# Kernel optimization log

Measured on AMD Instinct MI355X. Metric: run time of the kernel, lower is better.

The kernel has to match this reference:

```python
"""Hybrid bidirectional encoder layer (1 layer) with parallel head groups.

Inputs:
  x         (BATCH, SEQ, D_MODEL)   residual stream
  norm_w    (D_MODEL,)              pre-RMSNorm gain
  w_in      (D_MODEL, 4*CONV_WIDTH + 4*ATTN_WIDTH)  single combined input projection
  conv_w    (CONV_K, CONV_WIDTH)    depthwise centred width-3 convolution
  conv_b    (CONV_WIDTH,)           convolution bias
  q_norm_w  (HEAD_DIM,)             per-head query RMS gain (QK-norm)
  k_norm_w  (HEAD_DIM,)             per-head key RMS gain (QK-norm)
  rel_bias  (NUM_BUCKETS, ATTN_HEADS)  T5 relative-position bias table (shared by all layers)
  w_out     (MIX_WIDTH, D_MODEL)    single output projection over concatenated head groups
Output:
  (BATCH, SEQ, D_MODEL)
"""
import math
import jax, jax.numpy as jnp
from jax import lax

D_MODEL = 1024
BATCH = 2
SEQ = 16384
DEPTH = 1

MIX_WIDTH = D_MODEL
CONV_WIDTH = MIX_WIDTH // 2
ATTN_HEADS = 8
HEAD_DIM = (MIX_WIDTH - CONV_WIDTH) // ATTN_HEADS
ATTN_WIDTH = ATTN_HEADS * HEAD_DIM
CONV_K = 3
DILATED_CONFIGS = ((128, 1), (512, 4), (2048, 16))
Q_BLOCK = 128
NUM_BUCKETS = 32
MAX_DISTANCE = 1024
EPS = 1e-6
NEG = -1e30


def rmsnorm(x, w):
    xf = x.astype(jnp.float32)
    y = xf * lax.rsqrt(jnp.mean(xf * xf, axis=-1, keepdims=True) + EPS)
    return (y * w.astype(jnp.float32)).astype(x.dtype)


def t5_bucket(rel):
    """Bidirectional T5 bucket of rel = key_pos - query_pos (tokens), int32 -> int32 in [0, NUM_BUCKETS)."""
    half_b = NUM_BUCKETS // 2
    max_exact = half_b // 2
    ret = jnp.where(rel > 0, half_b, 0)
    n = jnp.abs(rel)
    nf = jnp.maximum(n, 1).astype(jnp.float32)
    large = max_exact + (jnp.log(nf / max_exact) / math.log(MAX_DISTANCE / max_exact)
                         * (half_b - max_exact)).astype(jnp.int32)
    large = jnp.minimum(large, half_b - 1)
    return ret + jnp.where(n < max_exact, n, large)


def dilated_window_attention(q, k, v, rel_bias, window, dilation):
    """Centred dilated sliding-window attention for one (window, dilation) pair.

    q, k, v: (b, s, nh, dh) (already QK-normed). Each query at i attends to i + dilation*j,
    j in [-window/(2*dilation), window/(2*dilation)]. Keys are gathered by stride: the
    sequence is split into `dilation` residue classes, each a contiguous sequence on which
    the pattern becomes a band of half-width `half`, swept in Q_BLOCK-query banded blocks.
    Returns output (b, s, nh, dh) float32 and log-sum-exp of the logits (b, s, nh).
    """
    b, s, nh, dh = q.shape
    half = window // (2 * dilation)
    length = s // dilation
    n_blk = -(-length // Q_BLOCK)
    padded = n_blk * Q_BLOCK
    kb_len = Q_BLOCK + 2 * half
    bd = b * dilation

    def to_residue(t):
        t = t.reshape(b, length, dilation, nh, dh)
        return t.transpose(0, 2, 3, 1, 4).reshape(bd, nh, length, dh)

    qr = jnp.pad(to_residue(q), ((0, 0), (0, 0), (0, padded - length), (0, 0)))
    qr = qr.reshape(bd, nh, n_blk, Q_BLOCK, dh)
    pad_kv = ((0, 0), (0, 0), (half, padded - length + half), (0, 0))
    kr = jnp.pad(to_residue(k), pad_kv)
    vr = jnp.pad(to_residue(v), pad_kv)

    key_idx = jnp.arange(n_blk)[:, None] * Q_BLOCK + jnp.arange(kb_len)[None, :]
    kblk = kr[:, :, key_idx]
    vblk = vr[:, :, key_idx]

    logits = jnp.einsum('bhnqd,bhnkd->bhnqk', qr, kblk,
                        preferred_element_type=jnp.float32) * (dh ** -0.5)

    rel = jnp.arange(kb_len)[None, :] - half - jnp.arange(Q_BLOCK)[:, None]
    band = jnp.abs(rel) <= half
    buckets = t5_bucket(jnp.clip(rel, -half, half) * dilation)
    bias = rel_bias[buckets].astype(jnp.float32).transpose(2, 0, 1)
    key_pos = key_idx - half
    key_ok = (key_pos >= 0) & (key_pos < length)
    mask = band[None, :, :] & key_ok[:, None, :]
    logits = jnp.where(mask[None, None], logits + bias[None, :, None], NEG)

    m = jnp.max(logits, axis=-1, keepdims=True)
    p = jnp.exp(logits - m)
    denom = jnp.sum(p, axis=-1, keepdims=True)
    o = jnp.einsum('bhnqk,bhnkd->bhnqd', p, vblk.astype(jnp.float32)) / denom
    lse = (m + jnp.log(denom))[..., 0]

    o = o.reshape(bd, nh, padded, dh)[:, :, :length]
    o = o.reshape(b, dilation, nh, length, dh).transpose(0, 3, 1, 2, 4).reshape(b, s, nh, dh)
    lse = lse.reshape(bd, nh, padded)[:, :, :length]
    lse = lse.reshape(b, dilation, nh, length).transpose(0, 3, 1, 2).reshape(b, s, nh)
    return o, lse


def short_gated_conv(u, gate_b, gate_c, conv_w, conv_b):
    """y = B * conv_w3(C * u), depthwise centred width-3 convolution. u: (b, s, CONV_WIDTH)."""
    pad = (CONV_K - 1) // 2
    z = lax.conv_general_dilated(gate_c * u, conv_w[:, None, :].astype(u.dtype),
                                 window_strides=(1,), padding=((pad, pad),),
                                 dimension_numbers=('NWC', 'WIO', 'NWC'),
                                 feature_group_count=CONV_WIDTH)
    return gate_b * (z + conv_b.astype(u.dtype))


def setup_inputs(seed: int = 0) -> dict:
    key = jax.random.key(seed)
    ks = jax.random.split(key, 9)
    proj_cols = 4 * CONV_WIDTH + 4 * ATTN_WIDTH
    x = jax.random.normal(ks[0], (BATCH, SEQ, D_MODEL), jnp.float32)
    norm_w = 1.0 + 0.05 * jax.random.normal(ks[1], (D_MODEL,), jnp.float32)
    w_in = jax.random.normal(ks[2], (D_MODEL, proj_cols), jnp.float32) * D_MODEL ** -0.5
    conv_w = jax.random.normal(ks[3], (CONV_K, CONV_WIDTH), jnp.float32) * CONV_K ** -0.5
    conv_b = 0.01 * jax.random.normal(ks[4], (CONV_WIDTH,), jnp.float32)
    q_norm_w = 1.0 + 0.05 * jax.random.normal(ks[5], (HEAD_DIM,), jnp.float32)
    k_norm_w = 1.0 + 0.05 * jax.random.normal(ks[6], (HEAD_DIM,), jnp.float32)
    rel_bias = 0.5 * jax.random.normal(ks[7], (NUM_BUCKETS, ATTN_HEADS), jnp.float32)
    w_out = jax.random.normal(ks[8], (MIX_WIDTH, D_MODEL), jnp.float32) * MIX_WIDTH ** -0.5
    return {"x": x, "norm_w": norm_w, "w_in": w_in, "conv_w": conv_w, "conv_b": conv_b,
            "q_norm_w": q_norm_w, "k_norm_w": k_norm_w, "rel_bias": rel_bias, "w_out": w_out}


def reference(x, norm_w, w_in, conv_w, conv_b, q_norm_w, k_norm_w, rel_bias, w_out):
    b, s, _ = x.shape
    for _layer in range(DEPTH):
        h = rmsnorm(x, norm_w)
        proj = jnp.einsum('bsd,de->bse', h, w_in)
        c, a = CONV_WIDTH, ATTN_WIDTH
        splits = [c, 2 * c, 3 * c, 4 * c, 4 * c + a, 4 * c + 2 * a, 4 * c + 3 * a]
        u, g_b, g_c, z_conv, q, k, v, z_attn = jnp.split(proj, splits, axis=-1)

        y_conv = short_gated_conv(u, g_b, g_c, conv_w, conv_b) * jax.nn.silu(z_conv)

        q = rmsnorm(q.reshape(b, s, ATTN_HEADS, HEAD_DIM), q_norm_w)
        k = rmsnorm(k.reshape(b, s, ATTN_HEADS, HEAD_DIM), k_norm_w)
        v = v.reshape(b, s, ATTN_HEADS, HEAD_DIM)
        outs, lses = [], []
        for window, dilation in DILATED_CONFIGS:
            o_i, lse_i = dilated_window_attention(q, k, v, rel_bias, window, dilation)
            outs.append(o_i)
            lses.append(lse_i)
        mix = jax.nn.softmax(jnp.stack(lses, axis=0), axis=0)
        o = jnp.einsum('gbsh,gbshd->bshd', mix, jnp.stack(outs, axis=0))
        y_attn = o.reshape(b, s, ATTN_WIDTH).astype(x.dtype) * jax.nn.silu(z_attn)

        y = jnp.concatenate([y_conv, y_attn], axis=-1)
        x = x + jnp.einsum('bse,ed->bsd', y, w_out)
    return x
```

## Files before the change

kernel.hip:

```cpp
#include <hip/hip_runtime.h>
#include <cstdio>
#include <cstdint>

#ifndef PROBE_PHASE
#define PROBE_PHASE -1
#endif
#ifndef STAGE
#define STAGE 4
#endif

namespace pg8 {
#define PG8_LAS __attribute__((address_space(3)))
typedef unsigned short bf16_t;
typedef short bf16x8 __attribute__((ext_vector_type(8)));
typedef float f32x4 __attribute__((ext_vector_type(4)));
typedef unsigned u32x4 __attribute__((ext_vector_type(4)));
typedef unsigned u32x2 __attribute__((ext_vector_type(2)));
constexpr int BM = 256, BK = 64, HALF = 128, HTB = HALF * BK * 2, STAGE_BYTES = 8 * HTB, NXCD = 8, WGM = 8;

__host__ __device__ __forceinline__ int lds_byte(int r, int c) { const int st = (r >> 4) * 2 + (c >> 5), rr = r & 15, cc = c & 31, ob = rr * 64 + cc * 2; return st * 1024 + (ob ^ (((ob >> 9) & 1) << 5)); }
__host__ __device__ __forceinline__ void stage_rc(int b, int& R, int& C) { const int st = b / 1024, sb = b % 1024, swz = sb ^ (((sb >> 9) & 1) << 5); R = (st >> 1) * 16 + swz / 64; C = (st & 1) * 32 + (swz % 64) / 2; }

struct Unit { int pm, pn; };
struct Gemm { const bf16_t* A; const bf16_t* Bt; int M, N, K; };
// ... 117 lines not shown
    }
    __device__ __forceinline__ void operator()(const f32x4 (&acc)[2][2][4][2], const Unit& u, int wr, int wc, int fr, int fq) const {
        const int row0 = u.pm * BM + wr * 64 + fr, col0 = u.pn * BM + wc * 32 + 4 * fq;
#pragma unroll
        for (int ai = 0; ai < 2; ++ai)
#pragma unroll
            for (int m = 0; m < 4; ++m) { const size_t off = (size_t)(row0 + ai * HALF + m * 16) * ldc + col0;
#pragma unroll
                for (int bj = 0; bj < 2; ++bj)
#pragma unroll
                    for (int n = 0; n < 2; ++n) *(f32x4*)(O + off + bj * HALF + n * 16) = acc[ai][bj][m][n]; }
    }
};

template <class Epi, class Sched, bool ALIGN_EPI = false, bool SP2 = false>
__device__ __forceinline__ void gemm_phase(PG8_LAS unsigned char* lds, const Gemm g, const Sched& S, const Epi& E) {
    const int tid = threadIdx.x, wid = __builtin_amdgcn_readfirstlane(tid >> 6), lane = tid & 63, wr = wid >> 2, wc = wid & 3, fr = lane & 15, fq = lane >> 4;
    const int K = g.K, nt = K / BK;
    unsigned voffA[2], voffB[2];
#pragma unroll
    for (int i = 0; i < 2; ++i) { int R, C; stage_rc(tid * 16 + i * 8192, R, C);
        voffA[i] = (unsigned)(R * K + C) * 2u; voffB[i] = (unsigned)(R * K + C) * 2u; }
    const size_t kstep = (size_t)(BK * 2);
    const size_t hstep = (size_t)HALF * K * 2;
    const size_t tstep = 2 * hstep;
    const unsigned ldsw = (unsigned)wid * 1024u;
    const int aoff = lds_byte(wr * 64 + fr, fq * 8), boff = lds_byte(wc * 32 + fr, fq * 8);
#define PG8_SA(b, h) (((b) * 2 + (h)) * HTB)
#define PG8_SB(b, h) ((4 + (b) * 2 + (h)) * HTB)
#define PG8_STAGE(bufoff, gbase, voff) do { _Pragma("unroll") for (int _i = 0; _i < 2; ++_i) \
        __builtin_amdgcn_global_load_lds((const unsigned*)((const char*)(gbase) + (voff)[_i]), (PG8_LAS unsigned*)(lds + (bufoff) + ldsw + _i * 8192), 16, 0, 0); } while (0)
#define PG8_LDA(dst, b, h) do { _Pragma("unroll") for (int m = 0; m < 4; ++m) _Pragma("unroll") for (int k = 0; k < 2; ++k) dst[m][k] = *(const PG8_LAS bf16x8*)(lds + PG8_SA(b, h) + aoff + m * 2048 + k * 1024); } while (0)
// ... 135 lines not shown
#undef PG8_STAGE
#undef PG8_LDA
#undef PG8_LDB
#undef PG8_MMA
#undef PG8_WAIT_V
#undef PG8_WAIT_L
#undef PG8_BAR
#undef PG8_SCHED
}
}

constexpr int D_MODEL = 1024, BATCH = 2, SEQ = 16384, M = BATCH * SEQ, NPROJ = 4096, AW = 512, NHEAD = 8;
constexpr int NWAVES = 8;
constexpr size_t MiB = 1u << 20;
constexpr size_t WS_CTL = 0, CTL_ZERO_BYTES = 32768;
constexpr size_t WS_TBG = 1 * MiB;
constexpr size_t WS_WIN = 2 * MiB;
constexpr size_t WS_WOUT = 10 * MiB;
constexpr size_t WS_LP4 = 12 * MiB, WS_LP16 = 13 * MiB;
constexpr size_t WS_XN = 16 * MiB;
constexpr size_t WS_SBT = 80 * MiB, WS_SBG = 82 * MiB;
constexpr size_t WS_Q = 144 * MiB, WS_K = 176 * MiB, WS_V = 208 * MiB, WS_ZG = 240 * MiB;
constexpr size_t WS_OP4 = 272 * MiB, WS_OP16 = 304 * MiB;
constexpr size_t WS_Y = 336 * MiB;
constexpr size_t WS_END = 400 * MiB;
constexpr int CW_BAR = 4096;

constexpr int RING_OFF = 0, RING_BYTES = 131072;
constexpr int LDSCTL_OFF = 146432, MISC_OFF = LDSCTL_OFF + 320;
constexpr int LDS_BYTES = 147456;
constexpr int XL_OFF = 131072;
static_assert(XL_OFF + 10752 <= LDSCTL_OFF, "LDS map");

#define GAS __attribute__((address_space(1)))
#define LAS __attribute__((address_space(3)))
typedef unsigned short bf16;
typedef unsigned v4u __attribute__((ext_vector_type(4)));
typedef float f32x4 __attribute__((ext_vector_type(4)));
typedef float f32x16 __attribute__((ext_vector_type(16)));
typedef short bf16x8 __attribute__((ext_vector_type(8)));
// ... 27 lines not shown
    return b;
}
__device__ __forceinline__ void xcd_barrier_complete(unsigned* bar, unsigned x, unsigned& nloc, unsigned& nx) {
    const unsigned G = gridDim.x * gridDim.y * gridDim.z;
    unsigned sum, cnt, mine, sp = 0u;
    for (;;) {
        sum = 0u; cnt = 0u; mine = 0u;
#pragma unroll
        for (unsigned j = 0; j < 16; ++j) { const unsigned c = xb_ld(&bar[XB_XCNT(j)]); sum += c; cnt += (c > 0u) ? 1u : 0u; mine = (j == x) ? c : mine; }
        if (sum == G) break;
        __builtin_amdgcn_s_sleep(1);
        if ((++sp & 255u) == 0u) { if (xb_ld(&bar[XB_TMO])) break; if (sp > XB_SPIN_CAP) { atomicAdd(&bar[XB_TMO], 1u); break; } }
    }
    nloc = mine > 0u ? mine : 1u; nx = cnt > 0u ? cnt : 1u;
}
__device__ __forceinline__ void xcd_barrier(const XcdBarrier& b) {
    asm volatile("s_waitcnt vmcnt(0)" ::: "memory");
    __syncthreads();
    if (threadIdx.x == 0) {
        unsigned* bar = b.bar;
        __builtin_amdgcn_s_waitcnt(0);
        unsigned nloc = b.st[0], nx = b.st[1];
        if (nloc == 0u) { xcd_barrier_complete(bar, b.x, nloc, nx); b.st[0] = nloc; b.st[1] = nx; }
        const unsigned old = xb_add(&bar[XB_XSUB(b.x)], 1u);
        const unsigned gen = old / nloc;
        if (old + 1u == (gen + 1u) * nloc) {
            __builtin_amdgcn_fence(__ATOMIC_RELEASE, "agent");
            asm volatile("s_waitcnt vmcnt(0)" ::: "memory");
            const unsigned og = xb_add(&bar[XB_TOP], 1u);
            const unsigned tg = og / nx;
            if (og + 1u == (tg + 1u) * nx) xb_add(&bar[XB_TOPGEN], 1u);
            else XB_SPIN(xb_ld(&bar[XB_TOPGEN]) == tg, bar);
            __builtin_amdgcn_fence(__ATOMIC_ACQUIRE, "agent");
            xb_add(&bar[XB_XGEN(b.x)], 1u);
            asm volatile("s_waitcnt vmcnt(0)" ::: "memory");
        } else {
            XB_SPIN(xb_ld(&bar[XB_XGEN(b.x)]) == gen, bar);
            __builtin_amdgcn_fence(__ATOMIC_ACQUIRE, "agent");
            asm volatile("s_waitcnt vmcnt(0)" ::: "memory");
        }
    }
    __syncthreads();
}

struct Frame {
    LAS unsigned char* lds;
    volatile LAS unsigned* MISC;
    gu32* ctl;
    int tid, lane, wave, vcu, G;
    const float *x, *norm_w, *w_in, *conv_w, *conv_b, *qw, *kw, *rel_bias, *w_out; float* out;
    bf16 *WinT, *WoutT, *XN, *Q, *K, *V, *ZG, *OP4, *OP16, *Y;
    float *TBG, *LP4, *LP16, *SBT, *SBG;
};
__device__ __forceinline__ float wave_sum(float v) {
#pragma unroll
    for (int o = 1; o < 64; o <<= 1) v += __shfl_xor(v, o);
    return v;
}
__device__ __forceinline__ float wave_max(float v) {
#pragma unroll
    for (int o = 1; o < 64; o <<= 1) v = fmaxf(v, __shfl_xor(v, o));
    return v;
}
__device__ __forceinline__ int win_row(int L) {
// ... 12 lines not shown
#pragma unroll
    for (int j = 0; j < 4; ++j) { const int n = (lane >> 3) + 8 * j; const LAS float* s = scr + (8 * c) * 33 + n;
        v4u o; o.x = pk2(s[0 * 33], s[1 * 33]); o.y = pk2(s[2 * 33], s[3 * 33]); o.z = pk2(s[4 * 33], s[5 * 33]); o.w = pk2(s[6 * 33], s[7 * 33]);
        const int dr = PERMUTE ? win_row(n0 + n) : (n0 + n);
        *(GAS v4u*)(WT + (size_t)dr * K + k0 + 8 * c) = o; }
    LDS_WAIT(); asm volatile("" ::: "memory");
}
__device__ __forceinline__ int t5_bucket(int rel) {
    const int n = rel < 0 ? -rel : rel; int b = rel > 0 ? 16 : 0;
    if (n < 8) return b + n;
    int large = 8 + (int)(logf((float)n / 8.f) / logf(128.f) * 8.f);
    if (large > 15) large = 15;
    return b + large;
}
__device__ __forceinline__ void p0_prologue(Frame& F) {
    LAS float* scr = (LAS float*)(F.lds + RING_OFF + F.wave * 16384);
    const int gw = F.vcu * NWAVES + F.wave, NGW = F.G * NWAVES;
    constexpr int I_IN = (D_MODEL / 64) * (NPROJ / 32), I_OUT = (D_MODEL / 64) * (D_MODEL / 32);
    for (int it = gw; it < I_IN + I_OUT; it += NGW) {
        if (it < I_IN) p0_transpose_item<true>(F.w_in, D_MODEL, NPROJ, F.WinT, scr, it, F.lane);
        else p0_transpose_item<false>(F.w_out, D_MODEL, D_MODEL, F.WoutT, scr, it - I_IN, F.lane);
    }
    f32x4 nw[4];
#pragma unroll
    for (int j = 0; j < 4; ++j) nw[j] = ((const f32x4*)F.norm_w)[F.lane + 64 * j];
    for (int m = gw; m < M; m += NGW) {
        const GAS f32x4* xr = (const GAS f32x4*)(F.x + (size_t)m * D_MODEL) + F.lane;
        f32x4 v[4]; float s = 0.f;
#pragma unroll
        for (int j = 0; j < 4; ++j) { v[j] = xr[64 * j]; s += (v[j].x * v[j].x + v[j].y * v[j].y) + (v[j].z * v[j].z + v[j].w * v[j].w); }
        const float rstd = 1.f / sqrtf(wave_sum(s) * (1.f / D_MODEL) + 1e-6f);
        GAS unsigned long long* o8 = (GAS unsigned long long*)(F.XN + (size_t)m * D_MODEL) + F.lane;
#pragma unroll
        for (int j = 0; j < 4; ++j) { const f32x4 y = v[j] * rstd * nw[j]; o8[64 * j] = (unsigned long long)pk2(y.x, y.y) | ((unsigned long long)pk2(y.z, y.w) << 32); }
    }
    if (blockIdx.x == 0) {
        const float mq = wave_max(fabsf(F.qw[F.lane])), mk = wave_max(fabsf(F.kw[F.lane]));
        float mb = 0.f;
#pragma unroll
        for (int j = 0; j < 4; ++j) mb = fmaxf(mb, fabsf(F.rel_bias[F.lane + 64 * j]));
        mb = wave_max(mb);
        const float M2 = (8.f * mq * mk + mb) * 1.4426950408889634f;
        for (int i = F.tid; i < 3 * 8 * 192; i += NWAVES * 64) {
            const int jp = i % 192, h = (i / 192) & 7, c = i / (192 * 8), j = jp - 32;
            const int dil = c == 0 ? 1 : (c == 1 ? 4 : 16);
            float v = -1e30f;
            if (j >= 0 && j <= 128) v = F.rel_bias[t5_bucket((j - 64) * dil) * 8 + h] * 1.4426950408889634f - M2;
            F.TBG[i] = v;
        }
    }
}

__device__ __forceinline__ int crow(int r, int hi) { return (r & 3) + 8 * (r >> 2) + 4 * hi; }
__device__ __forceinline__ unsigned cvtpk_s(float lo, float hi) { typedef float f2 __attribute__((ext_vector_type(2))); typedef __bf16 b2 __attribute__((ext_vector_type(2))); f2 v = {lo, hi}; b2 b = __builtin_convertvector(v, b2); return __builtin_bit_cast(unsigned, b); }
typedef short v4i16_t __attribute__((ext_vector_type(4)));
__device__ __forceinline__ s16x4 vtr(LAS const unsigned char* p) { return __builtin_bit_cast(s16x4, __builtin_amdgcn_ds_read_tr16_b64_v4i16((LAS v4i16_t*)p)); }

constexpr int AT_TILE = 8448, AT_KCH = 528, AT_VOFF = 4224, AT_VPC = 1056, AT_NT = 12;
// ... 4 lines not shown
struct TaskD { int dil, L, i0, hq, c, h, tok0; };
template <bool FINAL>
__device__ __forceinline__ TaskD unit_decode(int vcu, int i) {
    TaskD D; const int x = vcu >> 5, j = vcu & 31;
    int pair, r, blk;
    if (FINAL) { pair = 2 * x + (i >> 1); r = 0; blk = 2 * j + (i & 1); D.c = 0; D.dil = 1; D.L = SEQ; }
    else { pair = 2 * x + (i >> 2); const int k = i & 3;
        if (j < 16) { D.c = 1; D.dil = 4; D.L = SEQ / 4; r = j >> 2; blk = 4 * (j & 3) + k; } else { D.c = 2; D.dil = 16; D.L = SEQ / 16; r = j - 16; blk = k; } }
    D.h = pair & 7; D.hq = D.h * 64; D.tok0 = (pair >> 3) * SEQ + r; D.i0 = blk * 256;
    return D;
}
#define AT_BAR() do { asm volatile("s_waitcnt lgkmcnt(0)" ::: "memory"); __builtin_amdgcn_s_barrier(); asm volatile("" ::: "memory"); } while (0)
template <bool FINAL>
__device__ __forceinline__ void attn_units(Frame& F) {
    constexpr int u0 = 0, u1 = FINAL ? 4 : 8;
    const int lane = F.lane, w = F.wave, r32 = lane & 31, hi = lane >> 5;
    LAS unsigned char* L0 = F.lds;
    LAS unsigned short* stgb = (LAS unsigned short*)(F.lds + AT_OST + w * 4096);
    LAS float* tbl = (LAS float*)(F.lds + AT_TBL);
    LAS float* lw = (LAS float*)(F.lds + AT_LW) + w * 32;
    const int vaddr = AT_VOFF + ((lane >> 4) & 1) * 32 + (lane & 3) * 8 + (4 * hi + ((lane & 15) >> 2)) * 64;
    const bool isV = w >= 4; const int srow = 8 * (w & 3) + (lane >> 3), sch = lane & 7;
    const int sdst = isV ? (AT_VOFF + (sch >> 2) * (2 * AT_VPC) + (srow >> 4) * AT_VPC + (srow & 15) * 64 + (sch & 3) * 16) : (sch * AT_KCH + srow * 16);
    const bf16* ssrc = isV ? F.V : F.K;
    bf16x8 st[AT_NT], qn[4], qr[4];
#define STAGE_LOAD(D_) do { _Pragma("unroll") for (int t_ = 0; t_ < AT_NT; ++t_) { int key_ = (D_).i0 - 64 + 32 * t_ + srow; key_ = key_ < 0 ? 0 : (key_ > (D_).L - 1 ? (D_).L - 1 : key_); \
        st[t_] = *(const bf16x8*)(ssrc + (unsigned)(((D_).tok0 + (D_).dil * key_) * AW + (D_).hq + sch * 8)); } } while (0)
#define LOADQN(D_) do { const unsigned qo_ = (unsigned)(((D_).tok0 + (D_).dil * ((D_).i0 + 32 * w + r32)) * AW + (D_).hq + hi * 8); \
        _Pragma("unroll") for (int d0 = 0; d0 < 4; ++d0) qn[d0] = *(const bf16x8*)(F.Q + qo_ + d0 * 16); } while (0)
#define CHUNK(kc) do { const LAS unsigned char* tb_ = L0 + (w + (kc)) * AT_TILE; const int k0_ = i0w - 64 + 32 * (kc); \
        f32x16 a_; { const LAS float* tp_ = tbl + (32 + 32 * (kc) + 4 * hi - r32); \
            _Pragma("unroll") for (int rr = 0; rr < 16; ++rr) a_[rr] = tp_[(rr & 3) + 8 * (rr >> 2)]; } \
        if (k0_ < 0 || k0_ + 32 > D.L) { _Pragma("unroll") for (int rr = 0; rr < 16; ++rr) { const int key_ = k0_ + crow(rr, hi); if (key_ < 0 || key_ >= D.L) a_[rr] = -1e30f; } } \
        _Pragma("unroll") for (int d0 = 0; d0 < 4; ++d0) { const bf16x8 kf_ = *(const LAS bf16x8*)(tb_ + (2 * d0 + hi) * AT_KCH + r32 * 16); \
            a_ = __builtin_amdgcn_mfma_f32_32x32x16_bf16(kf_, qr[d0], a_, 0, 0, 0); } \
        _Pragma("unroll") for (int rr = 0; rr < 16; ++rr) { a_[rr] = __builtin_amdgcn_exp2f(a_[rr]); lsum += a_[rr]; } \
        v4u pw0_, pw1_; pw0_.x = cvtpk_s(a_[0], a_[1]); pw0_.y = cvtpk_s(a_[2], a_[3]); pw0_.z = cvtpk_s(a_[4], a_[5]); pw0_.w = cvtpk_s(a_[6], a_[7]); \
        pw1_.x = cvtpk_s(a_[8], a_[9]); pw1_.y = cvtpk_s(a_[10], a_[11]); pw1_.z = cvtpk_s(a_[12], a_[13]); pw1_.w = cvtpk_s(a_[14], a_[15]); \
        const LAS unsigned char* vb_ = tb_ + vaddr; \
        { s16x4 l0 = vtr(vb_), h0 = vtr(vb_ + 512), l1 = vtr(vb_ + AT_VPC), h1 = vtr(vb_ + AT_VPC + 512); \
          o0 = __builtin_amdgcn_mfma_f32_32x32x16_bf16(__builtin_bit_cast(bf16x8, pw0_), (bf16x8){l0[0], l0[1], l0[2], l0[3], h0[0], h0[1], h0[2], h0[3]}, o0, 0, 0, 0); \
          o0 = __builtin_amdgcn_mfma_f32_32x32x16_bf16(__builtin_bit_cast(bf16x8, pw1_), (bf16x8){l1[0], l1[1], l1[2], l1[3], h1[0], h1[1], h1[2], h1[3]}, o0, 0, 0, 0); } \
        { s16x4 l2 = vtr(vb_ + 2 * AT_VPC), h2 = vtr(vb_ + 2 * AT_VPC + 512), l3 = vtr(vb_ + 3 * AT_VPC), h3 = vtr(vb_ + 3 * AT_VPC + 512); \
          o1 = __builtin_amdgcn_mfma_f32_32x32x16_bf16(__builtin_bit_cast(bf16x8, pw0_), (bf16x8){l2[0], l2[1], l2[2], l2[3], h2[0], h2[1], h2[2], h2[3]}, o1, 0, 0, 0); \
          o1 = __builtin_amdgcn_mfma_f32_32x32x16_bf16(__builtin_bit_cast(bf16x8, pw1_), (bf16x8){l3[0], l3[1], l3[2], l3[3], h3[0], h3[1], h3[2], h3[3]}, o1, 0, 0, 0); } } while (0)
    TaskD D = unit_decode<FINAL>(F.vcu, u0);
    STAGE_LOAD(D); LOADQN(D);
    int tb_ch = -1;
    for (int u = u0; u < u1; ++u) {
        const TaskD Dn = unit_decode<FINAL>(F.vcu, u + 1 < u1 ? u + 1 : u);
        AT_BAR();
#pragma unroll
        for (int t_ = 0; t_ < AT_NT; ++t_) *(LAS bf16x8*)(L0 + t_ * AT_TILE + sdst) = st[t_];
        if (tb_ch != D.c * 8 + D.h) { tb_ch = D.c * 8 + D.h; if (F.tid < 192) tbl[F.tid] = F.TBG[tb_ch * 192 + F.tid]; }
#pragma unroll
        for (int d0 = 0; d0 < 4; ++d0) qr[d0] = qn[d0];
        AT_BAR();
        STAGE_LOAD(Dn); LOADQN(Dn);
        const int i0w = D.i0 + 32 * w;
        v4u p4[4], p16[4], zg[4]; float l4[4], l16[4];
#define FIN_LOAD(i) do { const int row = (i) * 8 + (lane >> 3), ch = lane & 7; const unsigned tok = (unsigned)(D.tok0 + i0w + row); const unsigned eo = tok * AW + D.hq + ch * 8; \
            p4[i] = *(const v4u*)(F.OP4 + eo); p16[i] = *(const v4u*)(F.OP16 + eo); zg[i] = *(const v4u*)(F.ZG + eo); l4[i] = F.LP4[tok * 8 + D.h]; l16[i] = F.LP16[tok * 8 + D.h]; } while (0)
        if (FINAL) { FIN_LOAD(0); }
        f32x16 o0 = {}, o1 = {}; float lsum = 0.f;
        CHUNK(0); CHUNK(1); CHUNK(2); CHUNK(3); CHUNK(4);
        lsum += __shfl_xor(lsum, 32);
#pragma unroll
        for (int rr = 0; rr < 16; rr += 2) {
            const unsigned a01 = cvtpk_s(o0[rr], o0[rr + 1]), b01 = cvtpk_s(o1[rr], o1[rr + 1]);
            const int q0 = crow(rr, hi), q1 = crow(rr + 1, hi);
            stgb[q0 * 64 + r32] = (unsigned short)(a01 & 0xffffu); stgb[q1 * 64 + r32] = (unsigned short)(a01 >> 16);
            stgb[q0 * 64 + 32 + r32] = (unsigned short)(b01 & 0xffffu); stgb[q1 * 64 + 32 + r32] = (unsigned short)(b01 >> 16);
        }
        if (FINAL) { if (hi == 0) lw[r32] = lsum; FIN_LOAD(1); FIN_LOAD(2); FIN_LOAD(3); }
        else { if (hi == 0) { float* lp = F.LP4 + (size_t)(D.c - 1) * (size_t)(256u << 10) + (unsigned)((D.tok0 + D.dil * (i0w + r32)) * 8 + D.h); *lp = lsum; } }
#pragma unroll
        for (int i = 0; i < 4; ++i) {
            const int row = i * 8 + (lane >> 3), ch = lane & 7;
            const unsigned tok = (unsigned)(D.tok0 + D.dil * (i0w + row));
            const v4u ov = *(const LAS v4u*)(stgb + row * 64 + ch * 8);
            if (!FINAL) {
                *(v4u*)(F.OP4 + (size_t)(D.c - 1) * (size_t)(16u << 20) + (tok * AW + D.hq + ch * 8)) = ov;
            } else {
                const float inv = 1.f / (lw[row] + l4[i] + l16[i]);
                float y[8];
#define SZ(x) pg8::silu_f(x)
                y[0] = (bflo(ov.x) + bflo(p4[i].x) + bflo(p16[i].x)) * inv * SZ(bflo(zg[i].x)); y[1] = (bfhi(ov.x) + bfhi(p4[i].x) + bfhi(p16[i].x)) * inv * SZ(bfhi(zg[i].x));
                y[2] = (bflo(ov.y) + bflo(p4[i].y) + bflo(p16[i].y)) * inv * SZ(bflo(zg[i].y)); y[3] = (bfhi(ov.y) + bfhi(p4[i].y) + bfhi(p16[i].y)) * inv * SZ(bfhi(zg[i].y));
                y[4] = (bflo(ov.z) + bflo(p4[i].z) + bflo(p16[i].z)) * inv * SZ(bflo(zg[i].z)); y[5] = (bfhi(ov.z) + bfhi(p4[i].z) + bfhi(p16[i].z)) * inv * SZ(bfhi(zg[i].z));
                y[6] = (bflo(ov.w) + bflo(p4[i].w) + bflo(p16[i].w)) * inv * SZ(bflo(zg[i].w)); y[7] = (bfhi(ov.w) + bfhi(p4[i].w) + bfhi(p16[i].w)) * inv * SZ(bfhi(zg[i].w));
#undef SZ
                v4u wv; wv.x = cvtpk_s(y[0], y[1]); wv.y = cvtpk_s(y[2], y[3]); wv.z = cvtpk_s(y[4], y[5]); wv.w = cvtpk_s(y[6], y[7]);
                *(v4u*)(F.Y + (tok * D_MODEL + 512 + D.hq + ch * 8)) = wv;
            }
        }
        D = Dn;
    }
    AT_BAR();
#undef STAGE_LOAD
#undef LOADQN
#undef CHUNK
#undef FIN_LOAD
}
__device__ __forceinline__ void conv_fixup_row(Frame& F, int idx, int lane) {
    const int pm = idx >> 1, last = idx & 1;
    const float* tcp = F.SBT + (size_t)(pm * 4 + (last ? 3 : 0)) * 512 + 8 * lane;
    const bool hasp = last || (pm % (SEQ / 256) != 0), hasn = !last || (pm % (SEQ / 256) != SEQ / 256 - 1);
    const float* tpp = last ? F.SBT + (size_t)(pm * 4 + 2) * 512 + 8 * lane : F.SBT + (size_t)((hasp ? pm - 1 : pm) * 4 + 3) * 512 + 8 * lane;
    const float* tnp = last ? F.SBT + (size_t)((hasn ? pm + 1 : pm) * 4 + 0) * 512 + 8 * lane : F.SBT + (size_t)(pm * 4 + 1) * 512 + 8 * lane;
    const float* gp = F.SBG + (size_t)(pm * 2 + last) * 512 + 8 * lane;
    float y[8];
#pragma unroll
    for (int i = 0; i < 8; ++i) {
        const float tp = hasp ? tpp[i] : 0.f, tn = hasn ? tnp[i] : 0.f;
        y[i] = gp[i] * (F.conv_w[8 * lane + i] * tp + F.conv_w[512 + 8 * lane + i] * tcp[i] + F.conv_w[1024 + 8 * lane + i] * tn + F.conv_b[8 * lane + i]);
    }
    v4u w; w.x = cvtpk_s(y[0], y[1]); w.y = cvtpk_s(y[2], y[3]); w.z = cvtpk_s(y[4], y[5]); w.w = cvtpk_s(y[6], y[7]);
    *(v4u*)(F.Y + (size_t)(pm * 256 + (last ? 255 : 0)) * D_MODEL + 8 * lane) = w;
}
__device__ __forceinline__ void attn_pass_a(Frame& F) {
    attn_units<false>(F);
    const int gw = F.vcu * NWAVES + F.wave, NGW = F.G * NWAVES;
    for (int idx = gw; idx < 2 * (M / 256); idx += NGW) conv_fixup_row(F, idx, F.lane);
}
__device__ __forceinline__ void attn_pass_b(Frame& F) {
    attn_units<true>(F);
}

struct Args { const float* in[9]; float* out; unsigned char* ws; int ph_lo, ph_hi; };
__global__ void __launch_bounds__(NWAVES * 64, 2) mega(Args args) {
    extern __shared__ __attribute__((aligned(16))) unsigned char lds[];
    Frame F;
    F.lds = (LAS unsigned char*)lds;
    F.MISC = (volatile LAS unsigned*)(F.lds + MISC_OFF);
    F.tid = threadIdx.x; F.lane = F.tid & 63; F.wave = __builtin_amdgcn_readfirstlane(F.tid >> 6);
    F.G = gridDim.x; { const int bx = blockIdx.x; F.vcu = (F.G % 8 == 0) ? (bx % 8) * (F.G / 8) + bx / 8 : bx; }
    unsigned char* ws = args.ws;
    F.ctl = (gu32*)(ws + WS_CTL);
    F.x = args.in[0]; F.norm_w = args.in[1]; F.w_in = args.in[2]; F.conv_w = args.in[3]; F.conv_b = args.in[4]; F.qw = args.in[5]; F.kw = args.in[6]; F.rel_bias = args.in[7]; F.w_out = args.in[8];
    F.out = args.out;
    F.WinT = (bf16*)(ws + WS_WIN); F.WoutT = (bf16*)(ws + WS_WOUT); F.XN = (bf16*)(ws + WS_XN);
    F.SBT = (float*)(ws + WS_SBT); F.SBG = (float*)(ws + WS_SBG); F.Q = (bf16*)(ws + WS_Q); F.K = (bf16*)(ws + WS_K); F.V = (bf16*)(ws + WS_V); F.ZG = (bf16*)(ws + WS_ZG);
    F.OP4 = (bf16*)(ws + WS_OP4); F.OP16 = (bf16*)(ws + WS_OP16); F.Y = (bf16*)(ws + WS_Y);
    F.TBG = (float*)(ws + WS_TBG); F.LP4 = (float*)(ws + WS_LP4); F.LP16 = (float*)(ws + WS_LP16);
    for (int u = F.tid; u < (LDS_BYTES - LDSCTL_OFF) / 4; u += NWAVES * 64) ((LAS unsigned*)(F.lds + LDSCTL_OFF))[u] = 0u;
    __syncthreads();
    const int lo = args.ph_lo, hi = args.ph_hi;
    const bool multi = (hi - lo) > 1;
    XcdBarrier bar; bar.bar = (unsigned*)(F.ctl + CW_BAR); bar.x = 0; bar.st = nullptr;
    if (multi) bar = xcd_barrier_post((unsigned*)(F.ctl + CW_BAR), F.MISC + 8);
#define IN(k) (lo <= (k) && (k) < hi)
#define BOTH(k) (IN(k) && IN((k) + 1))
    if (IN(0)) { p0_prologue(F); if (BOTH(0)) xcd_barrier(bar); }
    if (IN(1)) {
        pg8::Gemm g{F.XN, F.WinT, M, NPROJ, D_MODEL}; pg8::StaticOrder S; S.init(M, NPROJ, F.G, (int)blockIdx.x);
        { LAS float* cwl = (LAS float*)(F.lds + XL_OFF + 2048);
          for (int i = F.tid; i < 2048; i += NWAVES * 64) cwl[i] = i < 1536 ? F.conv_w[i] : F.conv_b[i - 1536];
          if (F.tid < 128) cwl[2048 + F.tid] = F.tid < 64 ? F.qw[F.tid] : F.kw[F.tid - 64];
          __syncthreads(); }
        pg8::EpiProj E{F.Y, F.Q, F.SBT, F.SBG, F.lds + XL_OFF};
        pg8::gemm_phase<pg8::EpiProj, pg8::StaticOrder, true, true>(F.lds + RING_OFF, g, S, E);
        if (BOTH(1)) xcd_barrier(bar);
    }
    if (IN(2)) { attn_pass_a(F); if (BOTH(2)) xcd_barrier(bar); }
    if (IN(3)) { attn_pass_b(F); if (BOTH(3)) xcd_barrier(bar); }
    if (IN(4)) {
        pg8::Gemm g{F.Y, F.WoutT, M, D_MODEL, D_MODEL}; pg8::StaticOrder S; S.init(M, D_MODEL, F.G, (int)blockIdx.x);
        pg8::EpiRes E{F.x, F.out, D_MODEL};
        pg8::gemm_phase<pg8::EpiRes, pg8::StaticOrder, true, true>(F.lds + RING_OFF, g, S, E);
    }
#undef IN
#undef BOTH
}

extern "C" void kernel_launch(void* const* d_in, const int* in_sizes, int n_in, void* d_out, int out_size, void* d_ws, size_t ws_size, hipStream_t stream) {
    static int grid = 0;
    if (grid == 0) {
        if (n_in != 9 || in_sizes[0] != M * D_MODEL || out_size != M * D_MODEL || ws_size < WS_END) { fprintf(stderr, "kernel_launch: unexpected shapes (n_in %d, in0 %d, out %d, ws %zu)\n", n_in, n_in > 0 ? in_sizes[0] : -1, out_size, ws_size); grid = -1; return; }
        int dev = 0, cus = 0, per_cu = 0;
        if (hipGetDevice(&dev) != hipSuccess || hipDeviceGetAttribute(&cus, hipDeviceAttributeMultiprocessorCount, dev) != hipSuccess) { grid = -1; return; }
        if (hipFuncSetAttribute((const void*)mega, hipFuncAttributeMaxDynamicSharedMemorySize, LDS_BYTES) != hipSuccess) { fprintf(stderr, "kernel_launch: hipFuncSetAttribute failed\n"); grid = -1; return; }
        if (hipOccupancyMaxActiveBlocksPerMultiprocessor(&per_cu, (const void*)mega, NWAVES * 64, LDS_BYTES) != hipSuccess || per_cu < 1) { fprintf(stderr, "kernel_launch: occupancy query says %d blocks per CU\n", per_cu); (void)hipGetLastError(); grid = -1; return; }
        grid = cus;
        if (grid != 256) { fprintf(stderr, "kernel_launch: built for a 256-CU device (got %d CUs)\n", cus); grid = -1; return; }
// ... 17 lines not shown
```

Baseline: 501.2 us.

## Software-pipeline attention chunk loop and compact workspace layout

Splits the attention chunk macro into separate stages (K-fragment load, bias-table load, V-transpose load, QK MFMA, exp, PV MFMA) and interleaves the next chunk's LDS loads with the current chunk's math, pinned in place by sched_barriers. The next unit's Q load moves into the last chunk, and the final-pass epilogue loads are deferred. It also derives the lane index from mbcnt instead of keeping tid and lane in the frame, to ease register pressure. The workspace is compacted so the OP4/OP16 buffers alias XN and the total footprint shrinks. This risks more live registers from the pipelined fragments and correctness hazards if XN is still live when OP4 is written.

```diff
diff --git a/kernel.hip b/kernel.hip
--- a/kernel.hip
+++ b/kernel.hip
@@ -8,6 +8,8 @@
 #ifndef STAGE
 #define STAGE 4
 #endif
+
+__device__ __forceinline__ int hw_lane() { return (int)__builtin_amdgcn_mbcnt_hi(~0u, __builtin_amdgcn_mbcnt_lo(~0u, 0u)); }
 
 namespace pg8 {
 #define PG8_LAS __attribute__((address_space(3)))
@@ -155,8 +157,8 @@
 };
 
 template <class Epi, class Sched, bool ALIGN_EPI = false, bool SP2 = false>
-__device__ __forceinline__ void gemm_phase(PG8_LAS unsigned char* lds, const Gemm g, const Sched& S, const Epi& E) {
-    const int tid = threadIdx.x, wid = __builtin_amdgcn_readfirstlane(tid >> 6), lane = tid & 63, wr = wid >> 2, wc = wid & 3, fr = lane & 15, fq = lane >> 4;
+__device__ __forceinline__ void gemm_phase(PG8_LAS unsigned char* lds, const Gemm g, const Sched& S, const Epi& E, const int widx) {
+    const int lane = hw_lane(), wid = widx, tid = wid * 64 + lane, wr = wid >> 2, wc = wid & 3, fr = lane & 15, fq = lane >> 4;
     const int K = g.K, nt = K / BK;
     unsigned voffA[2], voffB[2];
 #pragma unroll
@@ -322,16 +324,20 @@
 constexpr int NWAVES = 8;
 constexpr size_t MiB = 1u << 20;
 constexpr size_t WS_CTL = 0, CTL_ZERO_BYTES = 32768;
-constexpr size_t WS_TBG = 1 * MiB;
-constexpr size_t WS_WIN = 2 * MiB;
-constexpr size_t WS_WOUT = 10 * MiB;
-constexpr size_t WS_LP4 = 12 * MiB, WS_LP16 = 13 * MiB;
-constexpr size_t WS_XN = 16 * MiB;
-constexpr size_t WS_SBT = 80 * MiB, WS_SBG = 82 * MiB;
-constexpr size_t WS_Q = 144 * MiB, WS_K = 176 * MiB, WS_V = 208 * MiB, WS_ZG = 240 * MiB;
-constexpr size_t WS_OP4 = 272 * MiB, WS_OP16 = 304 * MiB;
-constexpr size_t WS_Y = 336 * MiB;
-constexpr size_t WS_END = 400 * MiB;
+#ifndef WS_SHIFT_MIB
+#define WS_SHIFT_MIB 0
+#endif
+constexpr size_t WS_SH = (size_t)WS_SHIFT_MIB * MiB;
+constexpr size_t WS_TBG = WS_SH + 1 * MiB;
+constexpr size_t WS_WIN = WS_SH + 2 * MiB;
+constexpr size_t WS_WOUT = WS_SH + 10 * MiB;
+constexpr size_t WS_LP4 = WS_SH + 12 * MiB, WS_LP16 = WS_SH + 13 * MiB;
+constexpr size_t WS_SBT = WS_SH + 14 * MiB, WS_SBG = WS_SH + 15 * MiB;
+constexpr size_t WS_XN = WS_SH + 16 * MiB;
+constexpr size_t WS_Q = WS_SH + 80 * MiB, WS_K = WS_SH + 112 * MiB, WS_V = WS_SH + 144 * MiB, WS_ZG = WS_SH + 176 * MiB;
+constexpr size_t WS_OP4 = WS_XN, WS_OP16 = WS_XN + 32 * MiB;
+constexpr size_t WS_Y = WS_SH + 208 * MiB;
+constexpr size_t WS_END = WS_SH + 272 * MiB;
 constexpr int CW_BAR = 4096;
 
 constexpr int RING_OFF = 0, RING_BYTES = 131072;
@@ -389,10 +395,10 @@
     }
     nloc = mine > 0u ? mine : 1u; nx = cnt > 0u ? cnt : 1u;
 }
-__device__ __forceinline__ void xcd_barrier(const XcdBarrier& b) {
+__device__ __forceinline__ void xcd_barrier(const XcdBarrier& b, const int wave) {
     asm volatile("s_waitcnt vmcnt(0)" ::: "memory");
     __syncthreads();
-    if (threadIdx.x == 0) {
+    if (wave == 0 && hw_lane() == 0) {
         unsigned* bar = b.bar;
         __builtin_amdgcn_s_waitcnt(0);
         unsigned nloc = b.st[0], nx = b.st[1];
@@ -422,7 +428,7 @@
     LAS unsigned char* lds;
     volatile LAS unsigned* MISC;
     gu32* ctl;
-    int tid, lane, wave, vcu, G;
+    int vcu, G, wave;
     const float *x, *norm_w, *w_in, *conv_w, *conv_b, *qw, *kw, *rel_bias, *w_out; float* out;
     bf16 *WinT, *WoutT, *XN, *Q, *K, *V, *ZG, *OP4, *OP16, *Y;
     float *TBG, *LP4, *LP16, *SBT, *SBG;
@@ -465,34 +471,35 @@
     return b + large;
 }
 __device__ __forceinline__ void p0_prologue(Frame& F) {
-    LAS float* scr = (LAS float*)(F.lds + RING_OFF + F.wave * 16384);
-    const int gw = F.vcu * NWAVES + F.wave, NGW = F.G * NWAVES;
+    const int lane_l = hw_lane(), wave_l = F.wave, tid_l = wave_l * 64 + lane_l;
+    LAS float* scr = (LAS float*)(F.lds + RING_OFF + wave_l * 16384);
+    const int gw = F.vcu * NWAVES + wave_l, NGW = F.G * NWAVES;
     constexpr int I_IN = (D_MODEL / 64) * (NPROJ / 32), I_OUT = (D_MODEL / 64) * (D_MODEL / 32);
     for (int it = gw; it < I_IN + I_OUT; it += NGW) {
-        if (it < I_IN) p0_transpose_item<true>(F.w_in, D_MODEL, NPROJ, F.WinT, scr, it, F.lane);
-        else p0_transpose_item<false>(F.w_out, D_MODEL, D_MODEL, F.WoutT, scr, it - I_IN, F.lane);
+        if (it < I_IN) p0_transpose_item<true>(F.w_in, D_MODEL, NPROJ, F.WinT, scr, it, lane_l);
+        else p0_transpose_item<false>(F.w_out, D_MODEL, D_MODEL, F.WoutT, scr, it - I_IN, lane_l);
     }
     f32x4 nw[4];
 #pragma unroll
-    for (int j = 0; j < 4; ++j) nw[j] = ((const f32x4*)F.norm_w)[F.lane + 64 * j];
+    for (int j = 0; j < 4; ++j) nw[j] = ((const f32x4*)F.norm_w)[lane_l + 64 * j];
     for (int m = gw; m < M; m += NGW) {
-        const GAS f32x4* xr = (const GAS f32x4*)(F.x + (size_t)m * D_MODEL) + F.lane;
+        const GAS f32x4* xr = (const GAS f32x4*)(F.x + (size_t)m * D_MODEL) + lane_l;
         f32x4 v[4]; float s = 0.f;
 #pragma unroll
         for (int j = 0; j < 4; ++j) { v[j] = xr[64 * j]; s += (v[j].x * v[j].x + v[j].y * v[j].y) + (v[j].z * v[j].z + v[j].w * v[j].w); }
         const float rstd = 1.f / sqrtf(wave_sum(s) * (1.f / D_MODEL) + 1e-6f);
-        GAS unsigned long long* o8 = (GAS unsigned long long*)(F.XN + (size_t)m * D_MODEL) + F.lane;
+        GAS unsigned long long* o8 = (GAS unsigned long long*)(F.XN + (size_t)m * D_MODEL) + lane_l;
 #pragma unroll
         for (int j = 0; j < 4; ++j) { const f32x4 y = v[j] * rstd * nw[j]; o8[64 * j] = (unsigned long long)pk2(y.x, y.y) | ((unsigned long long)pk2(y.z, y.w) << 32); }
     }
     if (blockIdx.x == 0) {
-        const float mq = wave_max(fabsf(F.qw[F.lane])), mk = wave_max(fabsf(F.kw[F.lane]));
+        const float mq = wave_max(fabsf(F.qw[lane_l])), mk = wave_max(fabsf(F.kw[lane_l]));
         float mb = 0.f;
 #pragma unroll
-        for (int j = 0; j < 4; ++j) mb = fmaxf(mb, fabsf(F.rel_bias[F.lane + 64 * j]));
+        for (int j = 0; j < 4; ++j) mb = fmaxf(mb, fabsf(F.rel_bias[lane_l + 64 * j]));
         mb = wave_max(mb);
         const float M2 = (8.f * mq * mk + mb) * 1.4426950408889634f;
-        for (int i = F.tid; i < 3 * 8 * 192; i += NWAVES * 64) {
+        for (int i = tid_l; i < 3 * 8 * 192; i += NWAVES * 64) {
             const int jp = i % 192, h = (i / 192) & 7, c = i / (192 * 8), j = jp - 32;
             const int dil = c == 0 ? 1 : (c == 1 ? 4 : 16);
             float v = -1e30f;
@@ -527,7 +534,7 @@
 template <bool FINAL>
 __device__ __forceinline__ void attn_units(Frame& F) {
     constexpr int u0 = 0, u1 = FINAL ? 4 : 8;
-    const int lane = F.lane, w = F.wave, r32 = lane & 31, hi = lane >> 5;
+    const int lane = hw_lane(), w = F.wave, tid_l = w * 64 + lane, r32 = lane & 31, hi = lane >> 5;
     LAS unsigned char* L0 = F.lds;
     LAS unsigned short* stgb = (LAS unsigned short*)(F.lds + AT_OST + w * 4096);
     LAS float* tbl = (LAS float*)(F.lds + AT_TBL);
@@ -536,27 +543,33 @@
     const bool isV = w >= 4; const int srow = 8 * (w & 3) + (lane >> 3), sch = lane & 7;
     const int sdst = isV ? (AT_VOFF + (sch >> 2) * (2 * AT_VPC) + (srow >> 4) * AT_VPC + (srow & 15) * 64 + (sch & 3) * 16) : (sch * AT_KCH + srow * 16);
     const bf16* ssrc = isV ? F.V : F.K;
-    bf16x8 st[AT_NT], qn[4], qr[4];
+    bf16x8 st[AT_NT], qr[4];
 #define STAGE_LOAD(D_) do { _Pragma("unroll") for (int t_ = 0; t_ < AT_NT; ++t_) { int key_ = (D_).i0 - 64 + 32 * t_ + srow; key_ = key_ < 0 ? 0 : (key_ > (D_).L - 1 ? (D_).L - 1 : key_); \
         st[t_] = *(const bf16x8*)(ssrc + (unsigned)(((D_).tok0 + (D_).dil * key_) * AW + (D_).hq + sch * 8)); } } while (0)
 #define LOADQN(D_) do { const unsigned qo_ = (unsigned)(((D_).tok0 + (D_).dil * ((D_).i0 + 32 * w + r32)) * AW + (D_).hq + hi * 8); \
-        _Pragma("unroll") for (int d0 = 0; d0 < 4; ++d0) qn[d0] = *(const bf16x8*)(F.Q + qo_ + d0 * 16); } while (0)
-#define CHUNK(kc) do { const LAS unsigned char* tb_ = L0 + (w + (kc)) * AT_TILE; const int k0_ = i0w - 64 + 32 * (kc); \
-        f32x16 a_; { const LAS float* tp_ = tbl + (32 + 32 * (kc) + 4 * hi - r32); \
-            _Pragma("unroll") for (int rr = 0; rr < 16; ++rr) a_[rr] = tp_[(rr & 3) + 8 * (rr >> 2)]; } \
-        if (k0_ < 0 || k0_ + 32 > D.L) { _Pragma("unroll") for (int rr = 0; rr < 16; ++rr) { const int key_ = k0_ + crow(rr, hi); if (key_ < 0 || key_ >= D.L) a_[rr] = -1e30f; } } \
-        _Pragma("unroll") for (int d0 = 0; d0 < 4; ++d0) { const bf16x8 kf_ = *(const LAS bf16x8*)(tb_ + (2 * d0 + hi) * AT_KCH + r32 * 16); \
-            a_ = __builtin_amdgcn_mfma_f32_32x32x16_bf16(kf_, qr[d0], a_, 0, 0, 0); } \
-        _Pragma("unroll") for (int rr = 0; rr < 16; ++rr) { a_[rr] = __builtin_amdgcn_exp2f(a_[rr]); lsum += a_[rr]; } \
-        v4u pw0_, pw1_; pw0_.x = cvtpk_s(a_[0], a_[1]); pw0_.y = cvtpk_s(a_[2], a_[3]); pw0_.z = cvtpk_s(a_[4], a_[5]); pw0_.w = cvtpk_s(a_[6], a_[7]); \
-        pw1_.x = cvtpk_s(a_[8], a_[9]); pw1_.y = cvtpk_s(a_[10], a_[11]); pw1_.z = cvtpk_s(a_[12], a_[13]); pw1_.w = cvtpk_s(a_[14], a_[15]); \
-        const LAS unsigned char* vb_ = tb_ + vaddr; \
-        { s16x4 l0 = vtr(vb_), h0 = vtr(vb_ + 512), l1 = vtr(vb_ + AT_VPC), h1 = vtr(vb_ + AT_VPC + 512); \
-          o0 = __builtin_amdgcn_mfma_f32_32x32x16_bf16(__builtin_bit_cast(bf16x8, pw0_), (bf16x8){l0[0], l0[1], l0[2], l0[3], h0[0], h0[1], h0[2], h0[3]}, o0, 0, 0, 0); \
-          o0 = __builtin_amdgcn_mfma_f32_32x32x16_bf16(__builtin_bit_cast(bf16x8, pw1_), (bf16x8){l1[0], l1[1], l1[2], l1[3], h1[0], h1[1], h1[2], h1[3]}, o0, 0, 0, 0); } \
-        { s16x4 l2 = vtr(vb_ + 2 * AT_VPC), h2 = vtr(vb_ + 2 * AT_VPC + 512), l3 = vtr(vb_ + 3 * AT_VPC), h3 = vtr(vb_ + 3 * AT_VPC + 512); \
-          o1 = __builtin_amdgcn_mfma_f32_32x32x16_bf16(__builtin_bit_cast(bf16x8, pw0_), (bf16x8){l2[0], l2[1], l2[2], l2[3], h2[0], h2[1], h2[2], h2[3]}, o1, 0, 0, 0); \
-          o1 = __builtin_amdgcn_mfma_f32_32x32x16_bf16(__builtin_bit_cast(bf16x8, pw1_), (bf16x8){l3[0], l3[1], l3[2], l3[3], h3[0], h3[1], h3[2], h3[3]}, o1, 0, 0, 0); } } while (0)
+        _Pragma("unroll") for (int d0 = 0; d0 < 4; ++d0) qr[d0] = *(const bf16x8*)(F.Q + qo_ + d0 * 16); } while (0)
+#define SBAR() __builtin_amdgcn_sched_barrier(0)
+#define LDK(kc, KF) do { const LAS unsigned char* tk_ = L0 + (w + (kc)) * AT_TILE + hi * AT_KCH + r32 * 16; \
+        _Pragma("unroll") for (int d0 = 0; d0 < 4; ++d0) KF[d0] = *(const LAS bf16x8*)(tk_ + 2 * d0 * AT_KCH); } while (0)
+#define LDT(kc, A) do { const int k0_ = i0w - 64 + 32 * (kc);     \
+        const LAS float* tp_ = tbl + ((k0_ >= 0 && k0_ < D.L) ? (32 + 32 * (kc) + 4 * hi - r32) : 0); \
+        _Pragma("unroll") for (int rr = 0; rr < 16; ++rr) A[rr] = tp_[(rr & 3) + 8 * (rr >> 2)]; } while (0)
+#define LDVH(kc, h) do { const LAS unsigned char* vb_ = L0 + (w + (kc)) * AT_TILE + vaddr; \
+        _Pragma("unroll") for (int pc = 2 * (h); pc < 2 * (h) + 2; ++pc) { vl[pc] = vtr(vb_ + pc * AT_VPC); vh[pc] = vtr(vb_ + pc * AT_VPC + 512); } } while (0)
+#define LDV(kc) do { LDVH(kc, 0); LDVH(kc, 1); } while (0)
+#define VFR(pc) (bf16x8){vl[pc][0], vl[pc][1], vl[pc][2], vl[pc][3], vh[pc][0], vh[pc][1], vh[pc][2], vh[pc][3]}
+#define SMM(KF, A) do { _Pragma("unroll") for (int d0 = 0; d0 < 4; ++d0) A = __builtin_amdgcn_mfma_f32_32x32x16_bf16(KF[d0], qr[d0], A, 0, 0, 0); } while (0)
+#define EXPK(A) do { _Pragma("unroll") for (int rr = 0; rr < 16; ++rr) A[rr] = __builtin_amdgcn_exp2f(A[rr]); \
+        ls0 += (A[0] + A[1]) + (A[2] + A[3]); ls1 += (A[4] + A[5]) + (A[6] + A[7]); ls2 += (A[8] + A[9]) + (A[10] + A[11]); ls3 += (A[12] + A[13]) + (A[14] + A[15]); \
+        pw0.x = cvtpk_s(A[0], A[1]); pw0.y = cvtpk_s(A[2], A[3]); pw0.z = cvtpk_s(A[4], A[5]); pw0.w = cvtpk_s(A[6], A[7]); \
+        pw1.x = cvtpk_s(A[8], A[9]); pw1.y = cvtpk_s(A[10], A[11]); pw1.z = cvtpk_s(A[12], A[13]); pw1.w = cvtpk_s(A[14], A[15]); } while (0)
+#define PVM() do { \
+        o0 = __builtin_amdgcn_mfma_f32_32x32x16_bf16(__builtin_bit_cast(bf16x8, pw0), VFR(0), o0, 0, 0, 0); \
+        o0 = __builtin_amdgcn_mfma_f32_32x32x16_bf16(__builtin_bit_cast(bf16x8, pw1), VFR(1), o0, 0, 0, 0); \
+        o1 = __builtin_amdgcn_mfma_f32_32x32x16_bf16(__builtin_bit_cast(bf16x8, pw0), VFR(2), o1, 0, 0, 0); \
+        o1 = __builtin_amdgcn_mfma_f32_32x32x16_bf16(__builtin_bit_cast(bf16x8, pw1), VFR(3), o1, 0, 0, 0); } while (0)
+#define CHUNK1(kc) do { LDVH(kc, 0); SBAR(); SMM(kf, aA); SBAR(); LDVH(kc, 1); if ((kc) < 4) { LDK((kc) + 1, kf); SBAR(); } else { LOADQN(Dn); SBAR(); } EXPK(aA); SBAR(); if ((kc) < 4) { LDT((kc) + 1, aA); SBAR(); } PVM(); SBAR(); } while (0)
+#define CHUNKS() do { LDK(0, kf); LDT(0, aA); SBAR(); CHUNK1(0); CHUNK1(1); CHUNK1(2); CHUNK1(3); CHUNK1(4); } while (0)
     TaskD D = unit_decode<FINAL>(F.vcu, u0);
     STAGE_LOAD(D); LOADQN(D);
     int tb_ch = -1;
@@ -565,18 +578,17 @@
         AT_BAR();
 #pragma unroll
         for (int t_ = 0; t_ < AT_NT; ++t_) *(LAS bf16x8*)(L0 + t_ * AT_TILE + sdst) = st[t_];
-        if (tb_ch != D.c * 8 + D.h) { tb_ch = D.c * 8 + D.h; if (F.tid < 192) tbl[F.tid] = F.TBG[tb_ch * 192 + F.tid]; }
-#pragma unroll
-        for (int d0 = 0; d0 < 4; ++d0) qr[d0] = qn[d0];
+        if (tb_ch != D.c * 8 + D.h) { tb_ch = D.c * 8 + D.h; if (tid_l < 192) tbl[tid_l] = F.TBG[tb_ch * 192 + tid_l]; }
         AT_BAR();
-        STAGE_LOAD(Dn); LOADQN(Dn);
+        STAGE_LOAD(Dn);
         const int i0w = D.i0 + 32 * w;
         v4u p4[4], p16[4], zg[4]; float l4[4], l16[4];
 #define FIN_LOAD(i) do { const int row = (i) * 8 + (lane >> 3), ch = lane & 7; const unsigned tok = (unsigned)(D.tok0 + i0w + row); const unsigned eo = tok * AW + D.hq + ch * 8; \
             p4[i] = *(const v4u*)(F.OP4 + eo); p16[i] = *(const v4u*)(F.OP16 + eo); zg[i] = *(const v4u*)(F.ZG + eo); l4[i] = F.LP4[tok * 8 + D.h]; l16[i] = F.LP16[tok * 8 + D.h]; } while (0)
-        if (FINAL) { FIN_LOAD(0); }
-        f32x16 o0 = {}, o1 = {}; float lsum = 0.f;
-        CHUNK(0); CHUNK(1); CHUNK(2); CHUNK(3); CHUNK(4);
+        if (false) { FIN_LOAD(0); }
+        f32x16 o0 = {}, o1 = {}, aA; float ls0 = 0.f, ls1 = 0.f, ls2 = 0.f, ls3 = 0.f; bf16x8 kf[4]; s16x4 vl[4], vh[4]; v4u pw0, pw1;
+        CHUNKS();
+        float lsum = (ls0 + ls1) + (ls2 + ls3);
         lsum += __shfl_xor(lsum, 32);
 #pragma unroll
         for (int rr = 0; rr < 16; rr += 2) {
@@ -585,7 +597,7 @@
             stgb[q0 * 64 + r32] = (unsigned short)(a01 & 0xffffu); stgb[q1 * 64 + r32] = (unsigned short)(a01 >> 16);
             stgb[q0 * 64 + 32 + r32] = (unsigned short)(b01 & 0xffffu); stgb[q1 * 64 + 32 + r32] = (unsigned short)(b01 >> 16);
         }
-        if (FINAL) { if (hi == 0) lw[r32] = lsum; FIN_LOAD(1); FIN_LOAD(2); FIN_LOAD(3); }
+        if (FINAL) { if (hi == 0) lw[r32] = lsum; FIN_LOAD(0); FIN_LOAD(1); FIN_LOAD(2); FIN_LOAD(3); }
         else { if (hi == 0) { float* lp = F.LP4 + (size_t)(D.c - 1) * (size_t)(256u << 10) + (unsigned)((D.tok0 + D.dil * (i0w + r32)) * 8 + D.h); *lp = lsum; } }
 #pragma unroll
         for (int i = 0; i < 4; ++i) {
@@ -612,7 +624,17 @@
     AT_BAR();
 #undef STAGE_LOAD
 #undef LOADQN
-#undef CHUNK
+#undef SBAR
+#undef LDK
+#undef LDT
+#undef LDV
+#undef LDVH
+#undef VFR
+#undef SMM
+#undef EXPK
+#undef PVM
+#undef CHUNK1
+#undef CHUNKS
 #undef FIN_LOAD
 }
 __device__ __forceinline__ void conv_fixup_row(Frame& F, int idx, int lane) {
@@ -634,7 +656,7 @@
 __device__ __forceinline__ void attn_pass_a(Frame& F) {
     attn_units<false>(F);
     const int gw = F.vcu * NWAVES + F.wave, NGW = F.G * NWAVES;
-    for (int idx = gw; idx < 2 * (M / 256); idx += NGW) conv_fixup_row(F, idx, F.lane);
+    for (int idx = gw; idx < 2 * (M / 256); idx += NGW) conv_fixup_row(F, idx, hw_lane());
 }
 __device__ __forceinline__ void attn_pass_b(Frame& F) {
     attn_units<true>(F);
@@ -646,8 +668,7 @@
     Frame F;
     F.lds = (LAS unsigned char*)lds;
     F.MISC = (volatile LAS unsigned*)(F.lds + MISC_OFF);
-    F.tid = threadIdx.x; F.lane = F.tid & 63; F.wave = __builtin_amdgcn_readfirstlane(F.tid >> 6);
-    F.G = gridDim.x; { const int bx = blockIdx.x; F.vcu = (F.G % 8 == 0) ? (bx % 8) * (F.G / 8) + bx / 8 : bx; }
+    F.wave = __builtin_amdgcn_readfirstlane((int)threadIdx.x >> 6); F.G = gridDim.x; { const int bx = blockIdx.x; F.vcu = (F.G % 8 == 0) ? (bx % 8) * (F.G / 8) + bx / 8 : bx; }
     unsigned char* ws = args.ws;
     F.ctl = (gu32*)(ws + WS_CTL);
     F.x = args.in[0]; F.norm_w = args.in[1]; F.w_in = args.in[2]; F.conv_w = args.in[3]; F.conv_b = args.in[4]; F.qw = args.in[5]; F.kw = args.in[6]; F.rel_bias = args.in[7]; F.w_out = args.in[8];
@@ -656,7 +677,7 @@
     F.SBT = (float*)(ws + WS_SBT); F.SBG = (float*)(ws + WS_SBG); F.Q = (bf16*)(ws + WS_Q); F.K = (bf16*)(ws + WS_K); F.V = (bf16*)(ws + WS_V); F.ZG = (bf16*)(ws + WS_ZG);
     F.OP4 = (bf16*)(ws + WS_OP4); F.OP16 = (bf16*)(ws + WS_OP16); F.Y = (bf16*)(ws + WS_Y);
     F.TBG = (float*)(ws + WS_TBG); F.LP4 = (float*)(ws + WS_LP4); F.LP16 = (float*)(ws + WS_LP16);
-    for (int u = F.tid; u < (LDS_BYTES - LDSCTL_OFF) / 4; u += NWAVES * 64) ((LAS unsigned*)(F.lds + LDSCTL_OFF))[u] = 0u;
+    for (int u = threadIdx.x; u < (LDS_BYTES - LDSCTL_OFF) / 4; u += NWAVES * 64) ((LAS unsigned*)(F.lds + LDSCTL_OFF))[u] = 0u;
     __syncthreads();
     const int lo = args.ph_lo, hi = args.ph_hi;
     const bool multi = (hi - lo) > 1;
@@ -664,23 +685,24 @@
     if (multi) bar = xcd_barrier_post((unsigned*)(F.ctl + CW_BAR), F.MISC + 8);
 #define IN(k) (lo <= (k) && (k) < hi)
 #define BOTH(k) (IN(k) && IN((k) + 1))
-    if (IN(0)) { p0_prologue(F); if (BOTH(0)) xcd_barrier(bar); }
+    if (IN(0)) { p0_prologue(F); if (BOTH(0)) xcd_barrier(bar, F.wave); }
     if (IN(1)) {
         pg8::Gemm g{F.XN, F.WinT, M, NPROJ, D_MODEL}; pg8::StaticOrder S; S.init(M, NPROJ, F.G, (int)blockIdx.x);
         { LAS float* cwl = (LAS float*)(F.lds + XL_OFF + 2048);
-          for (int i = F.tid; i < 2048; i += NWAVES * 64) cwl[i] = i < 1536 ? F.conv_w[i] : F.conv_b[i - 1536];
-          if (F.tid < 128) cwl[2048 + F.tid] = F.tid < 64 ? F.qw[F.tid] : F.kw[F.tid - 64];
+          const int tl = F.wave * 64 + hw_lane();
+          for (int i = tl; i < 2048; i += NWAVES * 64) cwl[i] = i < 1536 ? F.conv_w[i] : F.conv_b[i - 1536];
+          if (tl < 128) cwl[2048 + tl] = tl < 64 ? F.qw[tl] : F.kw[tl - 64];
           __syncthreads(); }
         pg8::EpiProj E{F.Y, F.Q, F.SBT, F.SBG, F.lds + XL_OFF};
-        pg8::gemm_phase<pg8::EpiProj, pg8::StaticOrder, true, true>(F.lds + RING_OFF, g, S, E);
-        if (BOTH(1)) xcd_barrier(bar);
-    }
-    if (IN(2)) { attn_pass_a(F); if (BOTH(2)) xcd_barrier(bar); }
-    if (IN(3)) { attn_pass_b(F); if (BOTH(3)) xcd_barrier(bar); }
+        pg8::gemm_phase<pg8::EpiProj, pg8::StaticOrder, true, true>(F.lds + RING_OFF, g, S, E, F.wave);
+        if (BOTH(1)) xcd_barrier(bar, F.wave);
+    }
+    if (IN(2)) { attn_pass_a(F); if (BOTH(2)) xcd_barrier(bar, F.wave); }
+    if (IN(3)) { attn_pass_b(F); if (BOTH(3)) xcd_barrier(bar, F.wave); }
     if (IN(4)) {
         pg8::Gemm g{F.Y, F.WoutT, M, D_MODEL, D_MODEL}; pg8::StaticOrder S; S.init(M, D_MODEL, F.G, (int)blockIdx.x);
         pg8::EpiRes E{F.x, F.out, D_MODEL};
-        pg8::gemm_phase<pg8::EpiRes, pg8::StaticOrder, true, true>(F.lds + RING_OFF, g, S, E);
+        pg8::gemm_phase<pg8::EpiRes, pg8::StaticOrder, true, true>(F.lds + RING_OFF, g, S, E, F.wave);
     }
 #undef IN
 #undef BOTH
```

Result: faster. 490.0 us (-2.3%).
